# Kernel optimization log

Measured on AMD Instinct MI355X. Metric: run time of the kernel, lower is better.

Reference implementation:

```python
"""Hybrid bidirectional encoder trunk: DEPTH layers of
  x += 1/2 * SwiGLU(RMSNorm(x))                       (macaron half-step FFN #1)
  x += W_out [ RMSNorm_g(NA heads) || GLA heads ]     (parallel head groups, one combined input projection)
  x += 1/2 * SwiGLU(RMSNorm(x))                       (macaron half-step FFN #2)
followed by a final RMSNorm.
NA heads: 2-D neighbourhood attention over a ROWS x GRID_W token grid, clamped min(8,ROWS) x 16 window,
learned per-head 2-D relative position bias. GLA heads: bidirectional gated linear attention with a
low-rank data-dependent forget gate (one chunked scan per direction, separate gate parameters, summed).
Input x: (BATCH, SEQ, D_MODEL) float32. Output: (BATCH, SEQ, D_MODEL).
"""
import jax, jax.numpy as jnp
from jax import lax
import numpy as np

D_MODEL = 1024
BATCH = 8
SEQ = 4096
DEPTH = 2

GRID_W = 64
WIN_H_MAX = 8
WIN_W = 16
COL_BLOCK = 16
COL_SLAB = 32
NA_HEADS = 8
NA_HEAD_DIM = 64
NA_WIDTH = NA_HEADS * NA_HEAD_DIM
GLA_HEADS = 4
GLA_DK = 64
GLA_DV = 128
GLA_QK_WIDTH = GLA_HEADS * GLA_DK
GLA_V_WIDTH = GLA_HEADS * GLA_DV
GLA_GATE_RANK = 16
GLA_TAU = 16.0
GLA_CHUNK = 64
MIX_WIDTH = NA_WIDTH + GLA_V_WIDTH
IN_SPLITS = (NA_WIDTH, NA_WIDTH, NA_WIDTH,
             GLA_QK_WIDTH, GLA_QK_WIDTH,
             GLA_V_WIDTH, GLA_V_WIDTH,
             GLA_GATE_RANK, GLA_GATE_RANK)
IN_WIDTH = sum(IN_SPLITS)
D_FF = 2816
EPS = 1e-6
NEG_INF = -1e30


def rmsnorm(x, g):
    xf = x.astype(jnp.float32)
    y = xf * lax.rsqrt(jnp.mean(xf * xf, axis=-1, keepdims=True) + EPS)
    return (y * g.astype(jnp.float32)).astype(x.dtype)


def swiglu(h, w_gate, w_up, w_down):
    return (jax.nn.silu(h @ w_gate) * (h @ w_up)) @ w_down


def split_heads(a, n):
    b, s, w = a.shape
    return a.reshape(b, s, n, w // n).transpose(0, 2, 1, 3)


def merge_heads(a):
    b, n, s, d = a.shape
    return a.transpose(0, 2, 1, 3).reshape(b, s, n * d)


def neighbourhood_attention(q, k, v, rpb):
    """q,k,v: [B,H,S,d]; rpb: [H, 2*WIN_H_MAX-1, 2*WIN_W-1]. Returns [B,H,S,d]."""
    B, H, S, d = q.shape
    rows = S // GRID_W
    wh = min(WIN_H_MAX, rows)
    q = q.reshape(B, H, rows, GRID_W, d)
    k = k.reshape(B, H, rows, GRID_W, d)
    v = v.reshape(B, H, rows, GRID_W, d)
    r = np.arange(rows)
    row_start = np.clip(r - wh // 2, 0, rows - wh)
    key_rows = row_start[:, None] + np.arange(wh)[None, :]
    dr = key_rows - r[:, None] + (WIN_H_MAX - 1)
    scale = NA_HEAD_DIM ** -0.5
    outs = []
    for j in range(GRID_W // COL_BLOCK):
        qc = np.arange(j * COL_BLOCK, (j + 1) * COL_BLOCK)
        col_start = np.clip(qc - WIN_W // 2, 0, GRID_W - WIN_W)
        c0 = int(np.clip(j * COL_BLOCK - WIN_W // 2, 0, GRID_W - COL_SLAB))
        kc = c0 + np.arange(COL_SLAB)
        valid = (kc[None, :] >= col_start[:, None]) & (kc[None, :] < col_start[:, None] + WIN_W)
        dc = np.clip(kc[None, :] - qc[:, None] + (WIN_W - 1), 0, 2 * WIN_W - 2)
        qb = q[:, :, :, j * COL_BLOCK:(j + 1) * COL_BLOCK]
        kb = k[:, :, :, c0:c0 + COL_SLAB][:, :, key_rows]
        vb = v[:, :, :, c0:c0 + COL_SLAB][:, :, key_rows]
        s = jnp.einsum('bhrqd,bhrwkd->bhrqwk', qb, kb).astype(jnp.float32) * scale
        bias = rpb[:, dr[:, None, :, None], dc[None, :, None, :]]
        s = s + bias[None].astype(jnp.float32)
        s = jnp.where(valid[:, None, :], s, NEG_INF)
        p = jax.nn.softmax(s.reshape(B, H, rows, COL_BLOCK, wh * COL_SLAB), axis=-1)
        p = p.reshape(B, H, rows, COL_BLOCK, wh, COL_SLAB).astype(v.dtype)
        outs.append(jnp.einsum('bhrqwk,bhrwkd->bhrqd', p, vb))
    o = jnp.concatenate(outs, axis=3)
    return o.reshape(B, H, S, d)


def gla_chunked(q, k, v, g, include_diag):
    """Chunked gated linear attention along axis 2 (one direction).
    q,k,g: [B,H,T,dk] (g = log forget gate <= 0), v: [B,H,T,dv]; float32. Returns [B,H,T,dv]."""
    B, H, T, dk = q.shape
    dv = v.shape[-1]
    n = T // GLA_CHUNK

    def to_chunks(a):
        return jnp.moveaxis(a.reshape(B, H, n, GLA_CHUNK, a.shape[-1]), 2, 0)

    t = np.arange(GLA_CHUNK)
    mask = (t[:, None] >= t[None, :]) if include_diag else (t[:, None] > t[None, :])

    def step(state, inp):
        qi, ki, vi, gi = inp
        b = jnp.cumsum(gi, axis=-2)
        inter = jnp.einsum('bhtd,bhde->bhte', qi * jnp.exp(b), state)
        diff = b[:, :, :, None, :] - b[:, :, None, :, :]
        decay = jnp.exp(jnp.where(mask[:, :, None], diff, -jnp.inf))
        a = jnp.einsum('bhtd,bhsd,bhtsd->bhts', qi, ki, decay)
        intra = jnp.einsum('bhts,bhse->bhte', a, vi)
        b_last = b[:, :, -1:, :]
        state = (jnp.exp(b_last[:, :, 0, :])[..., None] * state
                 + jnp.einsum('bhsd,bhse->bhde', ki * jnp.exp(b_last - b), vi))
        return state, inter + intra

    s0 = jnp.zeros((B, H, dk, dv), jnp.float32)
    _, o = lax.scan(step, s0, (to_chunks(q), to_chunks(k), to_chunks(v), to_chunks(g)))
    return jnp.moveaxis(o, 0, 2).reshape(B, H, T, dv)


def hybrid_layer(x, ffn1_norm, ffn1_wg, ffn1_wu, ffn1_wd, mix_norm, w_in, na_rpb, na_gain,
                 w_gate_f, b_gate_f, w_gate_b, b_gate_b, gla_gain, w_out,
                 ffn2_norm, ffn2_wg, ffn2_wu, ffn2_wd):
    x = x + 0.5 * swiglu(rmsnorm(x, ffn1_norm), ffn1_wg, ffn1_wu, ffn1_wd)

    h = rmsnorm(x, mix_norm)
    proj = h @ w_in
    offsets = list(np.cumsum(IN_SPLITS)[:-1])
    na_q, na_k, na_v, g_q, g_k, g_v, g_r, gf_code, gb_code = jnp.split(proj, offsets, axis=-1)

    na_o = neighbourhood_attention(split_heads(na_q, NA_HEADS), split_heads(na_k, NA_HEADS),
                                   split_heads(na_v, NA_HEADS), na_rpb)
    na_o = rmsnorm(merge_heads(na_o), na_gain)

    f32 = jnp.float32
    qg = split_heads(g_q, GLA_HEADS).astype(f32) * (GLA_DK ** -0.5)
    kg = split_heads(g_k, GLA_HEADS).astype(f32)
    vg = split_heads(g_v, GLA_HEADS).astype(f32)
    log_gf = jax.nn.log_sigmoid((gf_code @ w_gate_f + b_gate_f).astype(f32)) / GLA_TAU
    log_gb = jax.nn.log_sigmoid((gb_code @ w_gate_b + b_gate_b).astype(f32)) / GLA_TAU
    log_gf = split_heads(log_gf, GLA_HEADS)
    log_gb = split_heads(log_gb, GLA_HEADS)
    o_fwd = gla_chunked(qg, kg, vg, log_gf, True)
    flip = lambda a: jnp.flip(a, axis=2)
    o_bwd = flip(gla_chunked(flip(qg), flip(kg), flip(vg), flip(log_gb), False))
    gla_o = rmsnorm(o_fwd + o_bwd, gla_gain).astype(x.dtype)
    gla_o = merge_heads(gla_o) * jax.nn.silu(g_r)

    x = x + jnp.concatenate([na_o, gla_o], axis=-1) @ w_out

    x = x + 0.5 * swiglu(rmsnorm(x, ffn2_norm), ffn2_wg, ffn2_wu, ffn2_wd)
    return x


def setup_inputs(seed: int = 0) -> dict:
    key = jax.random.key(seed)
    ks = iter(jax.random.split(key, 32))
    nrm = lambda shape, s: jax.random.normal(next(ks), shape, jnp.float32) * s
    gain = lambda shape: 1.0 + nrm(shape, 0.02)
    L, D = DEPTH, D_MODEL
    return {
        "x": nrm((BATCH, SEQ, D), 1.0),
        "ffn1_norm": gain((L, D)),
        "ffn1_wg": nrm((L, D, D_FF), D ** -0.5),
        "ffn1_wu": nrm((L, D, D_FF), D ** -0.5),
        "ffn1_wd": nrm((L, D_FF, D), D_FF ** -0.5),
        "mix_norm": gain((L, D)),
        "w_in": nrm((L, D, IN_WIDTH), D ** -0.5),
        "na_rpb": nrm((L, NA_HEADS, 2 * WIN_H_MAX - 1, 2 * WIN_W - 1), 0.1),
        "na_gain": gain((L, NA_WIDTH)),
        "w_gate_f": nrm((L, GLA_GATE_RANK, GLA_QK_WIDTH), GLA_GATE_RANK ** -0.5),
        "b_gate_f": nrm((L, GLA_QK_WIDTH), 0.1),
        "w_gate_b": nrm((L, GLA_GATE_RANK, GLA_QK_WIDTH), GLA_GATE_RANK ** -0.5),
        "b_gate_b": nrm((L, GLA_QK_WIDTH), 0.1),
        "gla_gain": gain((L, GLA_DV)),
        "w_out": nrm((L, MIX_WIDTH, D), MIX_WIDTH ** -0.5),
        "ffn2_norm": gain((L, D)),
        "ffn2_wg": nrm((L, D, D_FF), D ** -0.5),
        "ffn2_wu": nrm((L, D, D_FF), D ** -0.5),
        "ffn2_wd": nrm((L, D_FF, D), D_FF ** -0.5),
        "final_norm": gain((D,)),
    }


def reference(x, ffn1_norm, ffn1_wg, ffn1_wu, ffn1_wd, mix_norm, w_in, na_rpb, na_gain,
              w_gate_f, b_gate_f, w_gate_b, b_gate_b, gla_gain, w_out,
              ffn2_norm, ffn2_wg, ffn2_wu, ffn2_wd, final_norm):
    for l in range(DEPTH):
        x = hybrid_layer(x, ffn1_norm[l], ffn1_wg[l], ffn1_wu[l], ffn1_wd[l], mix_norm[l], w_in[l],
                         na_rpb[l], na_gain[l], w_gate_f[l], b_gate_f[l], w_gate_b[l], b_gate_b[l],
                         gla_gain[l], w_out[l], ffn2_norm[l], ffn2_wg[l], ffn2_wu[l], ffn2_wd[l])
    return rmsnorm(x, final_norm)
```

## Files before the change

### kernel.hip

```cpp
#include <hip/hip_runtime.h>
#include <cstdio>
#include <cstdint>
namespace pg8 {
#define PG8_LAS __attribute__((address_space(3)))
typedef unsigned short bf16_t;
typedef short bf16x8 __attribute__((ext_vector_type(8)));
typedef float f32x4 __attribute__((ext_vector_type(4)));
typedef unsigned u32x4 __attribute__((ext_vector_type(4)));
constexpr int BM = 256, BK = 64, HALF = 128, HTB = HALF * BK * 2  , STAGE_BYTES = 8 * HTB, NXCD = 8, WGM = 8;

__host__ __device__ __forceinline__ int lds_byte(int r, int c) { const int st = (r >> 4) * 2 + (c >> 5), rr = r & 15, cc = c & 31, ob = rr * 64 + cc * 2; return st * 1024 + (ob ^ (((ob >> 9) & 1) << 5)); }
__host__ __device__ __forceinline__ void stage_rc(int b, int& R, int& C) { const int st = b / 1024, sb = b % 1024, swz = sb ^ (((sb >> 9) & 1) << 5); R = (st >> 1) * 16 + swz / 64; C = (st & 1) * 32 + (swz % 64) / 2; }
__host__ __device__ __forceinline__ int perm32(int rho) { const int n = rho >> 4, i = rho & 15; return 8 * (i >> 2) + 4 * n + (i & 3); }

struct Unit { int pm, pn; };
struct Gemm { const bf16_t* A; const bf16_t* Bt; int M, N, K; };

struct StaticOrder {
    int nM, nN, nwg, G, c;
    __host__ __device__ void init(int M, int N, int G_, int c_) { nM = M / BM; nN = N / BM; nwg = nM * nN; G = G_; c = c_; }
    __host__ __device__ bool next(int i, Unit& u) const {
        const long L = (long)i * G + c; if (L >= nwg) return false;
        int wgid = (int)L; { const int q = nwg / NXCD, r = nwg % NXCD, xcd = wgid % NXCD, off = wgid / NXCD; wgid = (xcd < r ? xcd * (q + 1) : r * (q + 1) + (xcd - r) * q) + off; }
        const int nig = WGM * nN, gid = wgid / nig, fm = gid * WGM, gsz = (nM - fm) < WGM ? (nM - fm) : WGM;
// ... 388 lines not shown
                const float cv = cf[dir * 16 + r];
                z[0] += cv * w0[0]; z[1] += cv * w0[1]; z[2] += cv * w0[2]; z[3] += cv * w0[3]; z[4] += cv * w1[0]; z[5] += cv * w1[1]; z[6] += cv * w1[2]; z[7] += cv * w1[3];
            }
#pragma unroll
            for (int dd = 0; dd < 8; ++dd) gl[(dir * 64 + t) * 65 + 8 * dg + dd] = log_sigmoid_f(z[dd]) * (1.0f / 16.0f);
        }
    }
    __syncthreads();
    {
        const int dir = tid >> 8, seg = (tid >> 6) & 3, d = tid & 63;
        float* gp = gl + (dir * 64 + 16 * seg) * 65 + d; float v[16];
#pragma unroll
        for (int tt = 0; tt < 16; ++tt) v[tt] = gp[tt * 65];
        if (dir == 0) {
#pragma unroll
            for (int tt = 1; tt < 16; ++tt) v[tt] += v[tt - 1];
        } else {
#pragma unroll
            for (int tt = 14; tt >= 0; --tt) v[tt] += v[tt + 1];
        }
        tot[(dir * 4 + seg) * 64 + d] = dir == 0 ? v[15] : v[0];
        __syncthreads();
        float off = 0.f;
        if (dir == 0) { for (int s2 = 0; s2 < 4; ++s2) if (s2 < seg) off += tot[s2 * 64 + d]; }
        else { for (int s2 = 0; s2 < 4; ++s2) if (s2 > seg) off += tot[(4 + s2) * 64 + d]; }
#pragma unroll
        for (int tt = 0; tt < 16; ++tt) gp[tt * 65] = v[tt] + off;
    }
    __syncthreads();
    {
        float q[8], k[8];
        q[0] = bflo(qv.x); q[1] = bfhi(qv.x); q[2] = bflo(qv.y); q[3] = bfhi(qv.y); q[4] = bflo(qv.z); q[5] = bfhi(qv.z); q[6] = bflo(qv.w); q[7] = bfhi(qv.w);
        k[0] = bflo(kv.x); k[1] = bfhi(kv.x); k[2] = bflo(kv.y); k[3] = bfhi(kv.y); k[4] = bflo(kv.z); k[5] = bfhi(kv.z); k[6] = bflo(kv.w); k[7] = bfhi(kv.w);
        float qf[8], kf[8], qb[8], kb[8];
#pragma unroll
        for (int dd = 0; dd < 8; ++dd) {
            const int d = 8 * dg + dd;
            const float bf = gl[t * 65 + d], bb = gl[(64 + t) * 65 + d], bfl = gl[63 * 65 + d], bb0 = gl[64 * 65 + d];
            qf[dd] = q[dd] * 0.125f * __expf(bf); kf[dd] = k[dd] * __expf(-bf);
            qb[dd] = q[dd] * 0.125f * __expf(bb); kb[dd] = k[dd] * __expf(-bb);
            T[d * 72 + t] = (bf16)(pk2(k[dd] * __expf(bfl - bf), 0.f) & 0xffffu);
            T[(64 + d) * 72 + t] = (bf16)(pk2(k[dd] * __expf(bb0 - bb), 0.f) & 0xffffu);
        }
        const size_t go = (tok0 + t) * 256 + h * 64 + 8 * dg; const size_t AS = (size_t)M * 256;
        u32x4 w;
        w.x = pk2(qf[0], qf[1]); w.y = pk2(qf[2], qf[3]); w.z = pk2(qf[4], qf[5]); w.w = pk2(qf[6], qf[7]); *(u32x4*)(GP + go) = w;
        w.x = pk2(kf[0], kf[1]); w.y = pk2(kf[2], kf[3]); w.z = pk2(kf[4], kf[5]); w.w = pk2(kf[6], kf[7]); *(u32x4*)(GP + AS + go) = w;
        w.x = pk2(qb[0], qb[1]); w.y = pk2(qb[2], qb[3]); w.z = pk2(qb[4], qb[5]); w.w = pk2(qb[6], qb[7]); *(u32x4*)(GP + 2 * AS + go) = w;
        w.x = pk2(kb[0], kb[1]); w.y = pk2(kb[2], kb[3]); w.z = pk2(kb[4], kb[5]); w.w = pk2(kb[6], kb[7]); *(u32x4*)(GP + 3 * AS + go) = w;
        if (tid < 128) { const int dir = tid >> 6, d = tid & 63; DEC[((size_t)(dir * 32 + bh) * 64 + c) * 64 + d] = __expf(dir ? gl[64 * 65 + d] : gl[63 * 65 + d]); }
    }
    __syncthreads();
#pragma unroll
    for (int i = 0; i < 2; ++i) {
        const int u = tid + 512 * i, dir = u >> 9, d = (u >> 3) & 63, j = u & 7;
        *(u32x4*)(KT + ((size_t)((tok0 >> 3) + j) * 512 + dir * 256 + h * 64 + d) * 8) = *(const u32x4*)(T + (dir * 64 + d) * 72 + 8 * j);
    }
    __syncthreads();
}

DI void gla_scan_item(const Args& A, int item, int wave, int lane) {
    unsigned char* R = WSP() + WS_R;
    const bf16* VT = (const bf16*)(R + R_VT); const bf16* KT = (const bf16*)(R + R_KT); const float* DEC = (const float*)(R + R_DEC); bf16* SBEF = (bf16*)(R + R_SBEF);
    const int es = item & 3, chain = item >> 2, dir = chain >> 5, bh = chain & 31, h = bh & 3, b = bh >> 2;
    const int c = lane & 15, g = lane >> 4, ebl = wave >> 2, db = wave & 3, e0 = 32 * es + 16 * ebl;
    const bf16* kp = KT + ((size_t)(b * 512 + g) * 512 + dir * 256 + h * 64 + 16 * db + c) * 8;
    const bf16* vp = VT + ((size_t)(b * 512 + g) * 1024 + 512 + h * 128 + e0 + c) * 8;
    const float* dp = DEC + (size_t)chain * 64 * 64 + 16 * db + 4 * g;
    bf16* sp = SBEF + ((size_t)chain * 64 * 128 + e0 + c) * 64 + 16 * db + 4 * g;
    f32x4 S = {0.f, 0.f, 0.f, 0.f};
#define SC_CH(n) (dir ? 63 - (n) : (n))
#define SC_LOAD(k, n) do { const int c_ = SC_CH((n) < 63 ? (n) : 63); a0##k = ld16(kp + (size_t)c_ * 32768); a1##k = ld16(kp + (size_t)c_ * 32768 + 16384); b0##k = ld16(vp + (size_t)c_ * 65536); b1##k = ld16(vp + (size_t)c_ * 65536 + 32768); dc##k = *(const f32x4*)(dp + c_ * 64); } while (0)
#define SC_STEP(k, n) do { u32x2 w_; w_.x = pk2(S[0], S[1]); w_.y = pk2(S[2], S[3]); *(u32x2*)(sp + (size_t)SC_CH(n) * 128 * 64) = w_; S = S * dc##k; S = mfma16(a0##k, b0##k, S); S = mfma16(a1##k, b1##k, S); } while (0)
    bf16x8 a00, a10, b00, b10, a01, a11, b01, b11, a02, a12, b02, b12, a03, a13, b03, b13; f32x4 dc0, dc1, dc2, dc3;
    SC_LOAD(0, 0); SC_LOAD(1, 1); SC_LOAD(2, 2); SC_LOAD(3, 3);
#pragma unroll 1
    for (int n = 0; n < 64; n += 4) {
        SC_STEP(0, n); SC_LOAD(0, n + 4);
        SC_STEP(1, n + 1); SC_LOAD(1, n + 5);
        SC_STEP(2, n + 2); SC_LOAD(2, n + 6);
        SC_STEP(3, n + 3); SC_LOAD(3, n + 7);
    }
#undef SC_CH
#undef SC_LOAD
#undef SC_STEP
}

DI void gla_out_item(const Args& A, int l, int item, int tb, int lane) {
    unsigned char* R = WSP() + WS_R;
    const bf16* VT = (const bf16*)(R + R_VT); const bf16* GP = (const bf16*)(R + R_GP); const bf16* SBEF = (const bf16*)(R + R_SBEF); const bf16* GR = (const bf16*)(R + R_GR); bf16* MIX = (bf16*)(R + R_MIX);
    const size_t AS = (size_t)M * 256;
    const int ck = item & 63, bh = item >> 6, h = bh & 3, b = bh >> 2, c = lane & 15, g = lane >> 4;
    const size_t tok0 = (size_t)b * SEQ + ck * 64;
    const size_t qo = (tok0 + 16 * tb + c) * 256 + h * 64 + 8 * g;
    const bf16x8 qf0 = ld16(GP + qo), qf1 = ld16(GP + qo + 32), qb0 = ld16(GP + 2 * AS + qo), qb1 = ld16(GP + 2 * AS + qo + 32);
    bf16x8 kfr[8], kbr[8];
#pragma unroll
    for (int i = 0; i < 8; ++i) {
        const size_t ko = (tok0 + 16 * (i >> 1) + c) * 256 + h * 64 + 8 * g + 32 * (i & 1);
        kfr[i] = ld16(GP + AS + ko); kbr[i] = ld16(GP + 3 * AS + ko);
    }
    const bf16* sf = SBEF + ((size_t)(bh * 64 + ck) * 128 + c) * 64 + 8 * g;
    const bf16* sbk = SBEF + ((size_t)((32 + bh) * 64 + ck) * 128 + c) * 64 + 8 * g;
    const bf16* vt = VT + ((size_t)((tok0 >> 3) + (g >> 1)) * 1024 + 512 + h * 128 + c) * 8 + 4 * (g & 1);
    u32x2 vv[2][8]; bf16x8 sv[2][8];
#define GO_LOAD(buf, eb0) do { _Pragma("unroll") for (int e_ = 0; e_ < 2; ++e_) { const bf16* v_ = vt + 128 * ((eb0) + e_); \
        vv[buf][4 * e_ + 0] = *(const u32x2*)(v_); vv[buf][4 * e_ + 1] = *(const u32x2*)(v_ + 16384); vv[buf][4 * e_ + 2] = *(const u32x2*)(v_ + 32768); vv[buf][4 * e_ + 3] = *(const u32x2*)(v_ + 49152); \
        sv[buf][4 * e_ + 0] = ld16(sf + ((eb0) + e_) * 1024); sv[buf][4 * e_ + 1] = ld16(sf + ((eb0) + e_) * 1024 + 32); sv[buf][4 * e_ + 2] = ld16(sbk + ((eb0) + e_) * 1024); sv[buf][4 * e_ + 3] = ld16(sbk + ((eb0) + e_) * 1024 + 32); } } while (0)
    GO_LOAD(0, 0);
    SCHED_FENCE();
    f32x4 at[4];
#pragma unroll
    for (int sb = 0; sb < 4; ++sb) {
        f32x4 f = {0.f, 0.f, 0.f, 0.f}, bk = {0.f, 0.f, 0.f, 0.f};
        f = mfma16(kfr[2 * sb], qf0, f); f = mfma16(kfr[2 * sb + 1], qf1, f);
        bk = mfma16(kbr[2 * sb], qb0, bk); bk = mfma16(kbr[2 * sb + 1], qb1, bk);
#pragma unroll
        for (int i = 0; i < 4; ++i) at[sb][i] = (16 * sb + 4 * g + i <= 16 * tb + c) ? f[i] : bk[i];
    }
    const bf16x8 p0 = pack8(at[0], at[1]), p1 = pack8(at[2], at[3]);
    SCHED_FENCE();
    f32x4 o[8]; float ss = 0.f;
#pragma unroll
    for (int bp = 0; bp < 4; ++bp) {
        if (bp < 3) GO_LOAD((bp + 1) & 1, 2 * bp + 2);
        SCHED_FENCE();
#pragma unroll
        for (int e = 0; e < 2; ++e) {
            f32x4 acc = {0.f, 0.f, 0.f, 0.f};
            const u32x2 v0 = vv[bp & 1][4 * e], v1 = vv[bp & 1][4 * e + 1], v2 = vv[bp & 1][4 * e + 2], v3 = vv[bp & 1][4 * e + 3];
            u32x4 a0; a0.x = v0.x; a0.y = v0.y; a0.z = v1.x; a0.w = v1.y; u32x4 a1; a1.x = v2.x; a1.y = v2.y; a1.z = v3.x; a1.w = v3.y;
            acc = mfma16(__builtin_bit_cast(bf16x8, a0), p0, acc); acc = mfma16(__builtin_bit_cast(bf16x8, a1), p1, acc);
            acc = mfma16(sv[bp & 1][4 * e], qf0, acc); acc = mfma16(sv[bp & 1][4 * e + 1], qf1, acc);
            acc = mfma16(sv[bp & 1][4 * e + 2], qb0, acc); acc = mfma16(sv[bp & 1][4 * e + 3], qb1, acc);
            o[2 * bp + e] = acc; ss += (acc[0] * acc[0] + acc[1] * acc[1]) + (acc[2] * acc[2] + acc[3] * acc[3]);
        }
        SCHED_FENCE();
    }
#undef GO_LOAD
    ss += __shfl_xor(ss, 16); ss += __shfl_xor(ss, 32);
    const float rstd = rsqrtf(ss * (1.0f / 128.0f) + EPS);
    const float* gain = INP(13) + l * 128 + 4 * g;
    const size_t tok = tok0 + 16 * tb + c;
#pragma unroll
    for (int eb = 0; eb < 8; ++eb) {
        const f32x4 gn = *(const f32x4*)(gain + 16 * eb);
        const u32x2 gr = *(const u32x2*)(GR + tok * 512 + h * 128 + 16 * eb + 4 * g);
        const float r0 = bflo(gr.x), r1 = bfhi(gr.x), r2 = bflo(gr.y), r3 = bfhi(gr.y);
        u32x2 w; w.x = pk2(o[eb][0] * rstd * gn[0] * silu_f(r0), o[eb][1] * rstd * gn[1] * silu_f(r1)); w.y = pk2(o[eb][2] * rstd * gn[2] * silu_f(r2), o[eb][3] * rstd * gn[3] * silu_f(r3));
        *(u32x2*)(MIX + tok * 1024 + 512 + h * 128 + 16 * eb + 4 * g) = w;
    }
}

DI void na_stage_rpb(int l, float* rpbs, int tid) {
    const float* rpb = INP(7) + (size_t)l * 8 * 465;
    for (int i = tid; i < 8 * 465; i += NWAVES * 64) rpbs[i] = rpb[i];
    __syncthreads();
}
DI void na_item(const Args& A, int l, float* nss, const float* rpbs, int item, int h, int lane) {
    unsigned char* R = WSP() + WS_R;
    const bf16* QK = (const bf16*)(R + R_QKNA); const bf16* VT = (const bf16*)(R + R_VT); bf16* MIX = (bf16*)(R + R_MIX);
    const float* rpb = rpbs + h * 465;
    const int c = lane & 15, g = lane >> 4;
    const int j = item & 3, r = (item >> 2) & 63, b = item >> 8;
    const int rs = min(max(r - 4, 0), 56), c0 = min(max(16 * j - 8, 0), 32);
    const size_t tokq = (size_t)b * SEQ + r * 64 + 16 * j + c;
    const bf16x8 q0 = ld16(QK + tokq * 1024 + h * 64 + 8 * g), q1 = ld16(QK + tokq * 1024 + h * 64 + 32 + 8 * g);
    const bf16* kbase = QK + ((size_t)b * SEQ + rs * 64 + c0 + c) * 1024 + 512 + h * 64 + 8 * g;
    const bf16* vbase = VT + ((size_t)((b * SEQ + rs * 64 + c0 + 4 * g) >> 3) * 1024 + h * 64 + c) * 8 + 4 * (g & 1);
    f32x4 st[8][2];
    bf16x8 kf[2][16];
#pragma unroll
    for (int bb = 0; bb < 2; ++bb)
#pragma unroll
        for (int i = 0; i < 16; ++i) kf[bb][i] = ld16(kbase + (size_t)(4 * bb + (i >> 2)) * 65536 + ((i >> 1) & 1) * 16384 + (i & 1) * 32);
    SCHED_FENCE();
    u32x2 vf[2][16];
#pragma unroll
    for (int bb = 0; bb < 2; ++bb) {
#pragma unroll
        for (int t = 0; t < 8; ++t) {
            f32x4 s = {0.f, 0.f, 0.f, 0.f}; s = mfma16(kf[bb][2 * t], q0, s); s = mfma16(kf[bb][2 * t + 1], q1, s); st[4 * bb + (t >> 1)][t & 1] = s;
        }
        SCHED_FENCE();
        if (bb == 0) {
#pragma unroll
            for (int i = 0; i < 16; ++i) vf[0][i] = *(const u32x2*)(vbase + (size_t)(i >> 3) * 65536 + 128 * ((i >> 1) & 3) + (i & 1) * 16384);
            SCHED_FENCE();
        }
    }
    const int qc = 16 * j + c, cs = min(max(qc - 8, 0), 48);
    float mx = -3.0e38f;
#pragma unroll
    for (int w = 0; w < 8; ++w) {
        const float* rp = rpb + (rs + w - r + 7) * 31;
#pragma unroll
        for (int hf = 0; hf < 2; ++hf)
#pragma unroll
            for (int i = 0; i < 4; ++i) {
                const int kc = c0 + 16 * hf + 4 * g + i; const bool valid = (kc >= cs) && (kc < cs + 16);
                const int dc = min(max(kc - qc + 15, 0), 30);
                const float bv = rp[dc];
                const float s = valid ? st[w][hf][i] * 0.125f + bv : -1.0e30f;
                st[w][hf][i] = s; mx = fmaxf(mx, s);
            }
    }
    mx = fmaxf(mx, __shfl_xor(mx, 16)); mx = fmaxf(mx, __shfl_xor(mx, 32));
    float sum = 0.f;
#pragma unroll
    for (int w = 0; w < 8; ++w)
#pragma unroll
        for (int hf = 0; hf < 2; ++hf)
#pragma unroll
            for (int i = 0; i < 4; ++i) { const float p = __expf(st[w][hf][i] - mx); st[w][hf][i] = p; sum += p; }
    sum += __shfl_xor(sum, 16); sum += __shfl_xor(sum, 32);
    f32x4 o[4];
#pragma unroll
    for (int db = 0; db < 4; ++db) o[db] = (f32x4){0.f, 0.f, 0.f, 0.f};
#pragma unroll
    for (int wp = 0; wp < 4; ++wp) {
        if (wp < 3) {
#pragma unroll
            for (int i = 0; i < 16; ++i) vf[(wp + 1) & 1][i] = *(const u32x2*)(vbase + (size_t)(2 * wp + 2 + (i >> 3)) * 65536 + 128 * ((i >> 1) & 3) + (i & 1) * 16384);
        }
        SCHED_FENCE();
#pragma unroll
        for (int ww = 0; ww < 2; ++ww) {
            const bf16x8 p = pack8(st[2 * wp + ww][0], st[2 * wp + ww][1]);
#pragma unroll
            for (int db = 0; db < 4; ++db) {
                const u32x2 lo = vf[wp & 1][8 * ww + 2 * db], hi = vf[wp & 1][8 * ww + 2 * db + 1];
                u32x4 v; v.x = lo.x; v.y = lo.y; v.z = hi.x; v.w = hi.y;
                o[db] = mfma16(__builtin_bit_cast(bf16x8, v), p, o[db]);
            }
        }
        SCHED_FENCE();
    }
    const float inv = 1.0f / sum; float ss = 0.f;
#pragma unroll
    for (int db = 0; db < 4; ++db) { o[db] = o[db] * inv; ss += (o[db][0] * o[db][0] + o[db][1] * o[db][1]) + (o[db][2] * o[db][2] + o[db][3] * o[db][3]); }
    ss += __shfl_xor(ss, 16); ss += __shfl_xor(ss, 32);
    if (g == 0) nss[h * 16 + c] = ss;
    __syncthreads();
    float tot = 0.f;
#pragma unroll
    for (int hh = 0; hh < 8; ++hh) tot += nss[hh * 16 + c];
    const float rstd = rsqrtf(tot * (1.0f / 512.0f) + EPS);
    const float* gain = INP(8) + l * 512 + h * 64 + 4 * g;
#pragma unroll
    for (int db = 0; db < 4; ++db) {
        const f32x4 gn = *(const f32x4*)(gain + 16 * db);
        u32x2 w; w.x = pk2(o[db][0] * rstd * gn[0], o[db][1] * rstd * gn[1]); w.y = pk2(o[db][2] * rstd * gn[2], o[db][3] * rstd * gn[3]);
        *(u32x2*)(MIX + tokq * 1024 + h * 64 + 16 * db + 4 * g) = w;
    }
    __syncthreads();
}

struct NaKV { bf16x8 k[4]; u32x2 v[8]; };
DI NaKV na_load_kv(const bf16* kbase, const bf16* vbase, int krel) {
    NaKV f;
#pragma unroll
    for (int i = 0; i < 4; ++i) f.k[i] = ld16(kbase + (size_t)krel * 65536 + (i >> 1) * 16384 + (i & 1) * 32);
#pragma unroll
    for (int i = 0; i < 8; ++i) f.v[i] = *(const u32x2*)(vbase + (size_t)krel * 65536 + 128 * (i >> 1) + (i & 1) * 16384);
    return f;
}
DI void na_pair(const NaKV& f, bf16x8 q0, bf16x8 q1, const float* rp  , const int (&dcv)[8], unsigned vmask, float& m, float& l, f32x4 (&o)[4]) {
    f32x4 s0 = {0.f, 0.f, 0.f, 0.f}, s1 = {0.f, 0.f, 0.f, 0.f};
    s0 = mfma16(f.k[0], q0, s0); s0 = mfma16(f.k[1], q1, s0);
    s1 = mfma16(f.k[2], q0, s1); s1 = mfma16(f.k[3], q1, s1);
    float sv[8]; float mx = -1.0e30f;
#pragma unroll
    for (int e = 0; e < 8; ++e) {
        const float raw = e < 4 ? s0[e] : s1[e - 4];
        const float bv = rp[dcv[e]];
        sv[e] = ((vmask >> e) & 1u) ? raw * 0.125f + bv : -1.0e30f;
        mx = fmaxf(mx, sv[e]);
    }
    mx = fmaxf(mx, __shfl_xor(mx, 16)); mx = fmaxf(mx, __shfl_xor(mx, 32));
    const float mn = fmaxf(m, mx), alpha = __expf(m - mn); m = mn;
    float ps = 0.f; f32x4 p0, p1;
#pragma unroll
    for (int e = 0; e < 4; ++e) { p0[e] = __expf(sv[e] - mn); p1[e] = __expf(sv[4 + e] - mn); ps += p0[e] + p1[e]; }
    l = l * alpha + ps;
    const bf16x8 p = pack8(p0, p1);
#pragma unroll
    for (int db = 0; db < 4; ++db) {
        u32x4 v; v.x = f.v[2 * db].x; v.y = f.v[2 * db].y; v.z = f.v[2 * db + 1].x; v.w = f.v[2 * db + 1].y;
        o[db] = mfma16(__builtin_bit_cast(bf16x8, v), p, o[db] * alpha);
    }
}
DI void na_strip(const Args& A, int l, float* nss, const float* rpbs, int item, int h, int lane) {
    unsigned char* R = WSP() + WS_R;
    const bf16* QK = (const bf16*)(R + R_QKNA); const bf16* VT = (const bf16*)(R + R_VT); bf16* MIX = (bf16*)(R + R_MIX);
    const float* rpb = rpbs + h * 465;
    const int c = lane & 15, g = lane >> 4;
    const int j = item & 3, r0 = ((item >> 2) & 15) * 4, b = item >> 6;
    const int c0 = min(max(16 * j - 8, 0), 32);
    const int kmin = min(max(r0 - 4, 0), 56), kmax = min(max(r0 + 3 - 4, 0), 56) + 7, nrows = kmax - kmin + 1;
    const int qc = 16 * j + c, cs = min(max(qc - 8, 0), 48);
    int dcv[8]; unsigned vmask = 0u;
#pragma unroll
    for (int e = 0; e < 8; ++e) { const int kc = c0 + 16 * (e >> 2) + 4 * g + (e & 3); if (kc >= cs && kc < cs + 16) vmask |= 1u << e; dcv[e] = min(max(kc - qc + 15, 0), 30); }
    bf16x8 q0[4], q1[4];
#pragma unroll
    for (int i = 0; i < 4; ++i) { const bf16* qp = QK + ((size_t)b * SEQ + (r0 + i) * 64 + 16 * j + c) * 1024 + h * 64 + 8 * g; q0[i] = ld16(qp); q1[i] = ld16(qp + 32); }
// ... 5 lines not shown
#pragma unroll
        for (int db = 0; db < 4; ++db) o[i][db] = (f32x4){0.f, 0.f, 0.f, 0.f}; }
    int rs[4];
#pragma unroll
    for (int i = 0; i < 4; ++i) rs[i] = min(max(r0 + i - 4, 0), 56);
#define NA_ROW(F, KR) do { _Pragma("unroll") for (int i_ = 0; i_ < 4; ++i_) { if ((KR) >= rs[i_] && (KR) <= rs[i_] + 7) na_pair(F, q0[i_], q1[i_], rpb + ((KR) - (r0 + i_) + 7) * 31, dcv, vmask, m[i_], ls[i_], o[i_]); } } while (0)
    NaKV fa = na_load_kv(kbase, vbase, 0), fb;
#pragma unroll 1
    for (int t = 0; t < nrows; t += 2) {
        fb = na_load_kv(kbase, vbase, min(t + 1, nrows - 1));
        SCHED_FENCE();
        NA_ROW(fa, kmin + t);
        SCHED_FENCE();
        fa = na_load_kv(kbase, vbase, min(t + 2, nrows - 1));
        SCHED_FENCE();
        if (t + 1 < nrows) NA_ROW(fb, kmin + t + 1);
        SCHED_FENCE();
    }
#undef NA_ROW
    float ssv[4];
#pragma unroll
    for (int i = 0; i < 4; ++i) {
        float lt = ls[i]; lt += __shfl_xor(lt, 16); lt += __shfl_xor(lt, 32);
        const float inv = 1.0f / lt; float ss = 0.f;
#pragma unroll
        for (int db = 0; db < 4; ++db) { o[i][db] = o[i][db] * inv; ss += (o[i][db][0] * o[i][db][0] + o[i][db][1] * o[i][db][1]) + (o[i][db][2] * o[i][db][2] + o[i][db][3] * o[i][db][3]); }
        ss += __shfl_xor(ss, 16); ss += __shfl_xor(ss, 32);
        ssv[i] = ss;
        if (g == 0) nss[(i * 8 + h) * 16 + c] = ss;
    }
    __syncthreads();
    const float* gain = INP(8) + l * 512 + h * 64 + 4 * g;
#pragma unroll
    for (int i = 0; i < 4; ++i) {
        float tot = 0.f;
#pragma unroll
        for (int hh = 0; hh < 8; ++hh) tot += nss[(i * 8 + hh) * 16 + c];
        const float rstd = rsqrtf(tot * (1.0f / 512.0f) + EPS);
        const size_t tokq = (size_t)b * SEQ + (r0 + i) * 64 + 16 * j + c;
#pragma unroll
        for (int db = 0; db < 4; ++db) {
            const f32x4 gn = *(const f32x4*)(gain + 16 * db);
            u32x2 w; w.x = pk2(o[i][db][0] * rstd * gn[0], o[i][db][1] * rstd * gn[1]); w.y = pk2(o[i][db][2] * rstd * gn[2], o[i][db][3] * rstd * gn[3]);
            *(u32x2*)(MIX + tokq * 1024 + h * 64 + 16 * db + 4 * g) = w;
        }
    }
    (void)ssv;
    __syncthreads();
}

#define XB_TMO      128
#define XB_XCNT(j)  (256  + 64 * (j))
#define XB_XSUB(j)  (1280 + 64 * (j))
#define XB_XGEN(j)  (2304 + 64 * (j))
#define XB_TOP      3328
#define XB_TOPGEN   3392
#define XCD_BAR_WORDS 3456
#define XB_SPIN_CAP (1u << 18)

__device__ __forceinline__ unsigned xb_ld(unsigned* p)              { return __hip_atomic_load(p, __ATOMIC_RELAXED, __HIP_MEMORY_SCOPE_AGENT); }
__device__ __forceinline__ unsigned xb_add(unsigned* p, unsigned v) { return __hip_atomic_fetch_add(p, v, __ATOMIC_RELAXED, __HIP_MEMORY_SCOPE_AGENT); }
__device__ __forceinline__ unsigned xb_xcc_id() { return (unsigned)__builtin_amdgcn_s_getreg((3 << 11) | 20) & 0xFu; }
#define XB_SPIN(cond, bar) do { unsigned _sp = 0; while (cond) { __builtin_amdgcn_s_sleep(1); \
    if ((++_sp & 255u) == 0u) { if (xb_ld(&(bar)[XB_TMO])) break; if (_sp > XB_SPIN_CAP) { atomicAdd(&(bar)[XB_TMO], 1u); break; } } } } while (0)

struct XcdBarrier {
    unsigned* bar; unsigned x;
    volatile LAS unsigned* st;
};

__device__ __forceinline__ XcdBarrier xcd_barrier_post(unsigned* bar, volatile LAS unsigned* st) {
    XcdBarrier b; b.bar = bar; b.x = xb_xcc_id(); b.st = st;
    if (threadIdx.x == 0) (void)xb_add(&bar[XB_XCNT(b.x)], 1u);
    return b;
}
__device__ __forceinline__ void xcd_barrier_complete(unsigned* bar, unsigned x, unsigned& nloc, unsigned& nx) {
    const unsigned G = gridDim.x * gridDim.y * gridDim.z;
    unsigned sum, cnt, mine, sp = 0u;
    for (;;) {
        sum = 0u; cnt = 0u; mine = 0u;
#pragma unroll
        for (unsigned j = 0; j < 16; ++j) { const unsigned c = xb_ld(&bar[XB_XCNT(j)]); sum += c; cnt += (c > 0u) ? 1u : 0u; mine = (j == x) ? c : mine; }
        if (sum == G) break;
        __builtin_amdgcn_s_sleep(1);
        if ((++sp & 255u) == 0u) { if (xb_ld(&bar[XB_TMO])) break; if (sp > XB_SPIN_CAP) { atomicAdd(&bar[XB_TMO], 1u); break; } }
    }
    nloc = mine > 0u ? mine : 1u; nx = cnt > 0u ? cnt : 1u;
}

__device__ __forceinline__ void xcd_barrier(const XcdBarrier& b) {
    asm volatile("s_waitcnt vmcnt(0)" ::: "memory");
    __syncthreads();
    if (threadIdx.x == 0) {
        unsigned* bar = b.bar;
        __builtin_amdgcn_s_waitcnt(0);
        unsigned nloc = b.st[0], nx = b.st[1];
        if (nloc == 0u) { xcd_barrier_complete(bar, b.x, nloc, nx); b.st[0] = nloc; b.st[1] = nx; }
        const unsigned old = xb_add(&bar[XB_XSUB(b.x)], 1u);
        const unsigned gen = old / nloc;
        if (old + 1u == (gen + 1u) * nloc) {
            __builtin_amdgcn_fence(__ATOMIC_RELEASE, "agent");
            asm volatile("s_waitcnt vmcnt(0)" ::: "memory");
            const unsigned og = xb_add(&bar[XB_TOP], 1u);
            const unsigned tg = og / nx;
            if (og + 1u == (tg + 1u) * nx) xb_add(&bar[XB_TOPGEN], 1u);
            else XB_SPIN(xb_ld(&bar[XB_TOPGEN]) == tg, bar);
            __builtin_amdgcn_fence(__ATOMIC_ACQUIRE, "agent");
            xb_add(&bar[XB_XGEN(b.x)], 1u);
            asm volatile("s_waitcnt vmcnt(0)" ::: "memory");
        } else {
            XB_SPIN(xb_ld(&bar[XB_XGEN(b.x)]) == gen, bar);
            __builtin_amdgcn_fence(__ATOMIC_ACQUIRE, "agent");
            asm volatile("s_waitcnt vmcnt(0)" ::: "memory");
        }
    }
    __syncthreads();
}

#define XL_SUB(j) (3456 + 64 * (j))
#define XL_GEN(j) (4480 + 64 * (j))
__device__ __forceinline__ void xcd_local_barrier(unsigned* bar, unsigned x, unsigned nloc) {
    asm volatile("s_waitcnt vmcnt(0)" ::: "memory");
    __syncthreads();
    if (threadIdx.x == 0) {
        const unsigned old = xb_add(&bar[XL_SUB(x)], 1u); const unsigned gen = old / nloc;
        if (old + 1u == (gen + 1u) * nloc) xb_add(&bar[XL_GEN(x)], 1u);
        else XB_SPIN(xb_ld(&bar[XL_GEN(x)]) == gen, bar);
        __builtin_amdgcn_fence(__ATOMIC_ACQUIRE, "agent");
        asm volatile("s_waitcnt vmcnt(0)" ::: "memory");
    }
    __syncthreads();
}
#ifndef REP_PRO
#define REP_PRO 1
#define REP_SYNC 1
#define REP_GEMM 1
#define REP_PREP 1
#define REP_SCAN 1
#define REP_OUT 1
#define REP_NA 1
#endif
#define LAUNDER_TID int t_ = threadIdx.x; asm volatile("" : "+v"(t_)); const int tid = t_, lane = t_ & 63, wave = __builtin_amdgcn_readfirstlane(t_ >> 6); (void)tid; (void)lane; (void)wave;
#define GSYNC() do { for (int r_ = 0; r_ < REP_SYNC; ++r_) xcd_barrier(xbar); } while (0)
#define LSYNC() do { for (int r_ = 0; r_ < REP_SYNC; ++r_) { if (xl) xcd_local_barrier(xbar.bar, xbar.x, (unsigned)(G >> 3)); else xcd_barrier(xbar); } } while (0)
__global__ void __launch_bounds__(NWAVES * 64, 2) fwd_megakernel(Args A) {
    extern __shared__ __attribute__((aligned(16))) unsigned char lds[];
    cg::grid_group grid = cg::this_grid();
    const int G = gridDim.x, bx = blockIdx.x;
    LAS unsigned char* ldsg = (LAS unsigned char*)lds;
    unsigned char* ws = WSP(); unsigned char* R = ws + WS_R;
    bf16* XB = (bf16*)(ws + WS_XB); float* SSQ = (float*)(ws + WS_SSQ); float* X = OUTP();
    bf16* H = (bf16*)(R + R_H); bf16* MIX = (bf16*)(R + R_MIX);

    if (threadIdx.x < 16) ((volatile LAS unsigned*)(ldsg + 131072 + 64))[threadIdx.x] = 0u;
    __syncthreads();
    volatile LAS unsigned* ldsw = (volatile LAS unsigned*)(ldsg + 131072 + 64);
    XcdBarrier xbar; xbar.bar = (unsigned*)ws; xbar.x = xb_xcc_id(); xbar.st = ldsw;
    if (threadIdx.x == 0) ldsw[4] = xb_add(&xbar.bar[XB_XCNT(xbar.x)], 1u);
    for (int rep = 0; rep < REP_PRO; ++rep) { LAUNDER_TID prologue(A, lds, wave, lane); }
    if (G > (1 << 20)) grid.sync();
    xcd_barrier(xbar);
    if (threadIdx.x == 0) {
        bool ok = (G % 8 == 0);
        for (unsigned j = 0; j < 16; ++j) { const unsigned cn = xb_ld(&xbar.bar[XB_XCNT(j)]); ok = ok && (cn == (j < 8 ? (unsigned)(G / 8) : 0u)); }
        ldsw[5] = ok ? (xbar.x + 8u * ldsw[4]) : (unsigned)bx; ldsw[6] = ok ? 1u : 0u;
    }
    __syncthreads();
    const int vcu = __builtin_amdgcn_readfirstlane((int)ldsw[5]);
    const bool xl = __builtin_amdgcn_readfirstlane((int)ldsw[6]) != 0;
    const int xq = vcu & 7, rk = vcu >> 3, nl = G >> 3;

#pragma unroll 1
    for (int l = 0; l < 2; ++l) {
        unsigned char* wb = ws + WS_W + (size_t)l * WL;
        for (int rep = 0; rep < REP_GEMM; ++rep) {
            pg8::Gemm gm{XB, (const bf16*)(wb + OW_GU1), M, 2 * DFF, DM}; pg8::StaticOrder S; S.init(M, 2 * DFF, G, vcu);
            EpiSwiGLU E{H, SSQ};
            pg8::gemm_phase<EpiSwiGLU, pg8::StaticOrder, true, true>(ldsg, gm, S, E);
        }
        LSYNC();
        for (int rep = 0; rep < REP_GEMM; ++rep) {
            pg8::Gemm gm{H, (const bf16*)(wb + OW_D1), M, DM, DFF}; pg8::StaticOrder S; S.init(M, DM, G, vcu);
            EpiResid E{(l == 0 && rep == 0) ? INP(0) : (const float*)nullptr, XB, SSQ, rep == 0 ? 0.5f : 0.f};
            pg8::gemm_phase<EpiResid, pg8::StaticOrder, true, true>(ldsg, gm, S, E);
        }
        GSYNC();
        for (int rep = 0; rep < REP_GEMM; ++rep) {
            pg8::Gemm gm{XB, (const bf16*)(wb + OW_INA), M, 2304, DM}; pg8::StaticOrder S; S.init(M, 2304, G, vcu);
            EpiProj E{(bf16*)(R + R_QKNA), (bf16*)(R + R_GQK), (bf16*)(R + R_GR), (bf16*)(R + R_CODES), SSQ};
            pg8::gemm_phase<EpiProj, pg8::StaticOrder, true, true>(ldsg, gm, S, E);
            pg8::Gemm gv{(const bf16*)(wb + OW_INB), XB, 1024, M, DM}; pg8::StaticOrder S2; S2.init(1024, M, G, vcu);
            EpiVT E2{(bf16*)(R + R_VT), SSQ};
            pg8::gemm_phase<EpiVT, pg8::StaticOrder, true, true>(ldsg, gv, S2, E2);
        }
        LSYNC();
        for (int rep = 0; rep < REP_PREP; ++rep) { LAUNDER_TID int ph_ = -1; for (int k = xl ? rk : vcu; k < (xl ? 256 : 2048); k += (xl ? nl : G)) { const int it = xl ? ((((xq << 2) | (k >> 6)) << 6) | (k & 63)) : k; const int h_ = (it >> 6) & 3; gla_prep_item(A, l, lds, it, tid, h_ != ph_); ph_ = h_; } }
        LSYNC();
        for (int rep = 0; rep < REP_SCAN; ++rep) { LAUNDER_TID for (int k = xl ? rk : vcu; k < (xl ? 32 : 256); k += (xl ? nl : G)) gla_scan_item(A, xl ? ((((k >> 4) * 32 + xq * 4 + ((k >> 2) & 3)) << 2) | (k & 3)) : k, wave, lane); }
        GSYNC();
        for (int rep = 0; rep < REP_OUT; ++rep) { LAUNDER_TID for (int k = xl ? rk : vcu; k < (xl ? 128 : 1024); k += (xl ? nl : G)) { const int idx = 2 * k + (wave >> 2); gla_out_item(A, l, xl ? ((((xq << 2) | (idx >> 6)) << 6) | (idx & 63)) : idx, wave & 3, lane); } }
        for (int rep = 0; rep < REP_NA; ++rep) { LAUNDER_TID na_stage_rpb(l, (float*)lds + 512, tid); if (G % 8 == 0) { for (int li = vcu >> 3; li < 64; li += (G >> 3)) na_strip(A, l, (float*)lds, (const float*)lds + 512, ((vcu & 7) << 6) | li, wave, lane); } else { for (int it = vcu; it < 512; it += G) na_strip(A, l, (float*)lds, (const float*)lds + 512, it, wave, lane); } }
        GSYNC();
        for (int rep = 0; rep < REP_GEMM; ++rep) {
            pg8::Gemm gm{MIX, (const bf16*)(wb + OW_OUT), M, DM, DM}; pg8::StaticOrder S; S.init(M, DM, G, vcu);
            EpiResid E{nullptr, XB, SSQ, rep == 0 ? 1.0f : 0.f};
            pg8::gemm_phase<EpiResid, pg8::StaticOrder, true, true>(ldsg, gm, S, E);
        }
        LSYNC();
        for (int rep = 0; rep < REP_GEMM; ++rep) {
            pg8::Gemm gm{XB, (const bf16*)(wb + OW_GU2), M, 2 * DFF, DM}; pg8::StaticOrder S; S.init(M, 2 * DFF, G, vcu);
            EpiSwiGLU E{H, SSQ};
            pg8::gemm_phase<EpiSwiGLU, pg8::StaticOrder, true, true>(ldsg, gm, S, E);
        }
        LSYNC();
        for (int rep = 0; rep < REP_GEMM; ++rep) {
            pg8::Gemm gm{H, (const bf16*)(wb + OW_D2), M, DM, DFF}; pg8::StaticOrder S; S.init(M, DM, G, vcu);
            EpiResid E{nullptr, XB, SSQ, rep == 0 ? 0.5f : 0.f};
            pg8::gemm_phase<EpiResid, pg8::StaticOrder, true, true>(ldsg, gm, S, E);
        }
        LSYNC();
    }
    {
        LAUNDER_TID
        const float* gn = INP(19);
        const int gw = vcu * NWAVES + wave, NGW = G * NWAVES;
        for (int m = xl ? xq * 4096 + rk * NWAVES + wave : gw; m < (xl ? (xq + 1) * 4096 : M); m += (xl ? nl * NWAVES : NGW)) {
            float s = lane < 16 ? SSQ[(size_t)m * 16 + lane] : 0.f; s = wave_sum(s);
            const float rstd = rsqrtf(s * (1.0f / DM) + EPS);
            f32x4* xr = (f32x4*)(X + (size_t)m * DM) + lane; const f32x4* gr = (const f32x4*)gn + lane; const u32x2* xb = (const u32x2*)(XB + (size_t)m * DM) + lane;
#pragma unroll
            for (int j = 0; j < 4; ++j) { const u32x2 bb = xb[64 * j]; const f32x4 v = {bflo(bb.x), bfhi(bb.x), bflo(bb.y), bfhi(bb.y)}; xr[64 * j] = v * rstd * gr[64 * j]; }
        }
    }
}

extern "C" void kernel_launch(void* const* d_in, const int* in_sizes, int n_in, void* d_out, int out_size, void* d_ws, size_t ws_size, hipStream_t stream) {
    static int grid = 0;
    if (grid == 0) {
        if (n_in != 20 || out_size != M * DM || ws_size < WS_END) { fprintf(stderr, "kernel_launch: unexpected shapes / workspace (n_in %d out %d ws %zu need %zu)\n", n_in, out_size, ws_size, (size_t)WS_END); grid = -1; return; }
        int dev = 0, cus = 0, per_cu = 0;
        hipGetDevice(&dev); hipDeviceGetAttribute(&cus, hipDeviceAttributeMultiprocessorCount, dev);
        hipFuncSetAttribute((const void*)fwd_megakernel, hipFuncAttributeMaxDynamicSharedMemorySize, LDS_BYTES);
        hipOccupancyMaxActiveBlocksPerMultiprocessor(&per_cu, (const void*)fwd_megakernel, NWAVES * 64, LDS_BYTES);
        if (per_cu < 1) per_cu = 1;
        grid = cus * per_cu;
        (void)hipGetLastError();
    }
    if (grid < 0) return;
    Args a{};
    for (int i = 0; i < 20; ++i) a.in[i] = (const float*)d_in[i];
    a.out = (float*)d_out; a.ws = (unsigned char*)d_ws;
    if (hipMemsetAsync(d_ws, 0, 32768, stream) != hipSuccess) { fprintf(stderr, "memset failed\n"); return; }
    void* args[] = {&a};
    hipError_t e = hipLaunchCooperativeKernel((const void*)fwd_megakernel, dim3(grid), dim3(NWAVES * 64), args, LDS_BYTES, stream);
    if (e != hipSuccess) fprintf(stderr, "cooperative launch failed: %s (grid %d)\n", hipGetErrorString(e), grid);
}
```

Before: 3.298 ms.

## Stage GLA output-phase operands through LDS with register prefetch of next item

Replaces the per-wave gla_out_item loop with a block-level phase that cooperatively loads K, V^T and chunk states for two items into padded LDS buffers. It prefetches the next item's global data into registers while computing the current one. The LDS scratch words are moved to the end of the LDS allocation to make room. The aim is coalesced, shared loads and hidden global latency, at the cost of more registers, two block barriers per item, and a larger LDS footprint that may affect occupancy.

Result: faster. 3.208 ms (-2.8%).

```diff
diff --git a/kernel.hip b/kernel.hip
--- a/kernel.hip
+++ b/kernel.hip
@@ -564,6 +564,100 @@
     }
 }
 
+constexpr int GO_KF = 0, GO_KB = 9216, GO_VT = 18432, GO_SF = 34816, GO_SB = 53248, GO_ITEM = 71680;
+struct GoStage { u32x4 r[16]; bf16x8 q[4]; };
+DI void go_gload(GoStage& st, int item, int t256, int tb, int lane) {
+    unsigned char* R = WSP() + WS_R;
+    const bf16* VT = (const bf16*)(R + R_VT); const bf16* GP = (const bf16*)(R + R_GP); const bf16* SBEF = (const bf16*)(R + R_SBEF);
+    const size_t AS = (size_t)M * 256;
+    const int ck = item & 63, bh = item >> 6, h = bh & 3, b = bh >> 2;
+    const size_t tok0 = (size_t)b * SEQ + ck * 64;
+#pragma unroll
+    for (int j = 0; j < 16; ++j) {
+        const int q = t256 + 256 * (j & 3);
+        const bf16* src;
+        if (j < 2)       { const int qq = t256 + 256 * j;       src = GP + AS + (tok0 + (qq >> 3)) * 256 + h * 64 + (qq & 7) * 8; }
+        else if (j < 4)  { const int qq = t256 + 256 * (j - 2); src = GP + 3 * AS + (tok0 + (qq >> 3)) * 256 + h * 64 + (qq & 7) * 8; }
+        else if (j < 8)  { src = VT + ((size_t)((tok0 >> 3) + (q >> 7)) * 1024 + 512 + h * 128 + (q & 127)) * 8; }
+        else if (j < 12) { src = SBEF + (size_t)(bh * 64 + ck) * 8192 + q * 8; }
+        else             { src = SBEF + (size_t)((32 + bh) * 64 + ck) * 8192 + q * 8; }
+        st.r[j] = *(const u32x4*)src;
+    }
+    const size_t qo = (tok0 + 16 * tb + (lane & 15)) * 256 + h * 64 + 8 * (lane >> 4);
+    st.q[0] = ld16(GP + qo); st.q[1] = ld16(GP + qo + 32); st.q[2] = ld16(GP + 2 * AS + qo); st.q[3] = ld16(GP + 2 * AS + qo + 32);
+}
+DI void go_lwrite(const GoStage& st, unsigned char* base, int t256) {
+#pragma unroll
+    for (int j = 0; j < 16; ++j) {
+        const int q = t256 + 256 * (j & 3); unsigned char* dst;
+        if (j < 2)       { const int qq = t256 + 256 * j;       dst = base + GO_KF + (qq >> 3) * 144 + (qq & 7) * 16; }
+        else if (j < 4)  { const int qq = t256 + 256 * (j - 2); dst = base + GO_KB + (qq >> 3) * 144 + (qq & 7) * 16; }
+        else if (j < 8)  { dst = base + GO_VT + q * 16; }
+        else if (j < 12) { dst = base + GO_SF + (q >> 3) * 144 + (q & 7) * 16; }
+        else             { dst = base + GO_SB + (q >> 3) * 144 + (q & 7) * 16; }
+        *(u32x4*)dst = st.r[j];
+    }
+}
+DI void go_compute(int l, const unsigned char* base, const bf16x8 (&qq)[4], int item, int tb, int lane) {
+    unsigned char* R = WSP() + WS_R;
+    const bf16* GR = (const bf16*)(R + R_GR); bf16* MIX = (bf16*)(R + R_MIX);
+    const int ck = item & 63, bh = item >> 6, h = bh & 3, b = bh >> 2, c = lane & 15, g = lane >> 4;
+    const size_t tok0 = (size_t)b * SEQ + ck * 64;
+    const bf16x8 qf0 = qq[0], qf1 = qq[1], qb0 = qq[2], qb1 = qq[3];
+    f32x4 at[4];
+#pragma unroll
+    for (int sb = 0; sb < 4; ++sb) {
+        const unsigned char* kf = base + GO_KF + (16 * sb + c) * 144 + g * 16; const unsigned char* kb = base + GO_KB + (16 * sb + c) * 144 + g * 16;
+        f32x4 f = {0.f, 0.f, 0.f, 0.f}, bk = {0.f, 0.f, 0.f, 0.f};
+        f = mfma16(*(const bf16x8*)kf, qf0, f); f = mfma16(*(const bf16x8*)(kf + 64), qf1, f);
+        bk = mfma16(*(const bf16x8*)kb, qb0, bk); bk = mfma16(*(const bf16x8*)(kb + 64), qb1, bk);
+#pragma unroll
+        for (int i = 0; i < 4; ++i) at[sb][i] = (16 * sb + 4 * g + i <= 16 * tb + c) ? f[i] : bk[i];
+    }
+    const bf16x8 p0 = pack8(at[0], at[1]), p1 = pack8(at[2], at[3]);
+    f32x4 o[8]; float ss = 0.f;
+#pragma unroll
+    for (int eb = 0; eb < 8; ++eb) {
+        const unsigned char* vp = base + GO_VT + (g >> 1) * 2048 + (16 * eb + c) * 16 + (g & 1) * 8;
+        const u32x2 v0 = *(const u32x2*)vp, v1 = *(const u32x2*)(vp + 4096), v2 = *(const u32x2*)(vp + 8192), v3 = *(const u32x2*)(vp + 12288);
+        u32x4 a0; a0.x = v0.x; a0.y = v0.y; a0.z = v1.x; a0.w = v1.y; u32x4 a1; a1.x = v2.x; a1.y = v2.y; a1.z = v3.x; a1.w = v3.y;
+        const unsigned char* sfp = base + GO_SF + (16 * eb + c) * 144 + g * 16; const unsigned char* sbp = base + GO_SB + (16 * eb + c) * 144 + g * 16;
+        f32x4 acc = {0.f, 0.f, 0.f, 0.f};
+        acc = mfma16(__builtin_bit_cast(bf16x8, a0), p0, acc); acc = mfma16(__builtin_bit_cast(bf16x8, a1), p1, acc);
+        acc = mfma16(*(const bf16x8*)sfp, qf0, acc); acc = mfma16(*(const bf16x8*)(sfp + 64), qf1, acc);
+        acc = mfma16(*(const bf16x8*)sbp, qb0, acc); acc = mfma16(*(const bf16x8*)(sbp + 64), qb1, acc);
+        o[eb] = acc; ss += (acc[0] * acc[0] + acc[1] * acc[1]) + (acc[2] * acc[2] + acc[3] * acc[3]);
+    }
+    ss += __shfl_xor(ss, 16); ss += __shfl_xor(ss, 32);
+    const float rstd = rsqrtf(ss * (1.0f / 128.0f) + EPS);
+    const float* gain = INP(13) + l * 128 + 4 * g;
+    const size_t tok = tok0 + 16 * tb + c;
+#pragma unroll
+    for (int eb = 0; eb < 8; ++eb) {
+        const f32x4 gn = *(const f32x4*)(gain + 16 * eb);
+        const u32x2 gr = *(const u32x2*)(GR + tok * 512 + h * 128 + 16 * eb + 4 * g);
+        const float r0 = bflo(gr.x), r1 = bfhi(gr.x), r2 = bflo(gr.y), r3 = bfhi(gr.y);
+        u32x2 w; w.x = pk2(o[eb][0] * rstd * gn[0] * silu_f(r0), o[eb][1] * rstd * gn[1] * silu_f(r1)); w.y = pk2(o[eb][2] * rstd * gn[2] * silu_f(r2), o[eb][3] * rstd * gn[3] * silu_f(r3));
+        *(u32x2*)(MIX + tok * 1024 + 512 + h * 128 + 16 * eb + 4 * g) = w;
+    }
+}
+DI int go_item(bool xl, int xq, int k, int half) { const int idx = 2 * k + half; return xl ? ((((xq << 2) | (idx >> 6)) << 6) | (idx & 63)) : idx; }
+DI void gla_out_phase(int l, unsigned char* ldsb, int tid, int wave, int lane, bool xl, int xq, int k0, int kend, int kstep) {
+    const int half = wave >> 2, tb = wave & 3, t256 = tid & 255;
+    unsigned char* base = ldsb + half * GO_ITEM;
+    if (k0 >= kend) return;
+    GoStage st; go_gload(st, go_item(xl, xq, k0, half), t256, tb, lane);
+    for (int k = k0; k < kend; k += kstep) {
+        go_lwrite(st, base, t256);
+        bf16x8 qq[4] = {st.q[0], st.q[1], st.q[2], st.q[3]};
+        __syncthreads();
+        if (k + kstep < kend) go_gload(st, go_item(xl, xq, k + kstep, half), t256, tb, lane);
+        SCHED_FENCE();
+        go_compute(l, base, qq, go_item(xl, xq, k, half), tb, lane);
+        __syncthreads();
+    }
+}
+
 DI void na_stage_rpb(int l, float* rpbs, int tid) {
     const float* rpb = INP(7) + (size_t)l * 8 * 465;
     for (int i = tid; i < 8 * 465; i += NWAVES * 64) rpbs[i] = rpb[i];
@@ -875,9 +969,9 @@
     bf16* XB = (bf16*)(ws + WS_XB); float* SSQ = (float*)(ws + WS_SSQ); float* X = OUTP();
     bf16* H = (bf16*)(R + R_H); bf16* MIX = (bf16*)(R + R_MIX);
 
-    if (threadIdx.x < 16) ((volatile LAS unsigned*)(ldsg + 131072 + 64))[threadIdx.x] = 0u;
-    __syncthreads();
-    volatile LAS unsigned* ldsw = (volatile LAS unsigned*)(ldsg + 131072 + 64);
+    if (threadIdx.x < 16) ((volatile LAS unsigned*)(ldsg + (LDS_BYTES - 128)))[threadIdx.x] = 0u;
+    __syncthreads();
+    volatile LAS unsigned* ldsw = (volatile LAS unsigned*)(ldsg + (LDS_BYTES - 128));
     XcdBarrier xbar; xbar.bar = (unsigned*)ws; xbar.x = xb_xcc_id(); xbar.st = ldsw;
     if (threadIdx.x == 0) ldsw[4] = xb_add(&xbar.bar[XB_XCNT(xbar.x)], 1u);
     for (int rep = 0; rep < REP_PRO; ++rep) { LAUNDER_TID prologue(A, lds, wave, lane); }
@@ -921,7 +1015,7 @@
         LSYNC();
         for (int rep = 0; rep < REP_SCAN; ++rep) { LAUNDER_TID for (int k = xl ? rk : vcu; k < (xl ? 32 : 256); k += (xl ? nl : G)) gla_scan_item(A, xl ? ((((k >> 4) * 32 + xq * 4 + ((k >> 2) & 3)) << 2) | (k & 3)) : k, wave, lane); }
         GSYNC();
-        for (int rep = 0; rep < REP_OUT; ++rep) { LAUNDER_TID for (int k = xl ? rk : vcu; k < (xl ? 128 : 1024); k += (xl ? nl : G)) { const int idx = 2 * k + (wave >> 2); gla_out_item(A, l, xl ? ((((xq << 2) | (idx >> 6)) << 6) | (idx & 63)) : idx, wave & 3, lane); } }
+        for (int rep = 0; rep < REP_OUT; ++rep) { LAUNDER_TID gla_out_phase(l, lds, tid, wave, lane, xl, xq, xl ? rk : vcu, xl ? 128 : 1024, xl ? nl : G); }
         for (int rep = 0; rep < REP_NA; ++rep) { LAUNDER_TID na_stage_rpb(l, (float*)lds + 512, tid); if (G % 8 == 0) { for (int li = vcu >> 3; li < 64; li += (G >> 3)) na_strip(A, l, (float*)lds, (const float*)lds + 512, ((vcu & 7) << 6) | li, wave, lane); } else { for (int it = vcu; it < 512; it += G) na_strip(A, l, (float*)lds, (const float*)lds + 512, it, wave, lane); } }
         GSYNC();
         for (int rep = 0; rep < REP_GEMM; ++rep) {
```
